# Optimization experiments

Measured on AMD Instinct MI355X. Metric: run time of the kernel, lower is better.

## Reference

```python
"""Hybrid bidirectional encoder trunk: DEPTH layers of parallel head groups (grouped-query attention with qk-RMSNorm and 2-D axial rotary | differential attention with partial rotary), dense SwiGLU FFN, adaLN shift/scale/gate conditioning, and a final conditioned RMSNorm.
The same parameter arrays are applied to two request groups.
Inputs: x_prompt (BATCH, SEQ, D_MODEL), x_sample (DEC_BATCH, DEC_SEQ, D_MODEL), c_prompt (BATCH, D_MODEL), c_sample (DEC_BATCH, D_MODEL); per-layer weights stacked on a leading DEPTH axis.
Outputs: (y_prompt (BATCH, SEQ, D_MODEL), y_sample (DEC_BATCH, DEC_SEQ, D_MODEL)).
"""
import math
import jax, jax.numpy as jnp
from jax import lax

D_MODEL = 1024
BATCH = 2
SEQ = 16384
DEPTH = 2
DEC_BATCH = 1
DEC_SEQ = 16384

HEAD_DIM = 64
A_HEADS = 8
A_KV_HEADS = 2
A_GROUP = A_HEADS // A_KV_HEADS
B_HEADS = 4
B_V_DIM = 2 * HEAD_DIM
A_WIDTH = A_HEADS * HEAD_DIM
B_WIDTH = B_HEADS * B_V_DIM
MIX_WIDTH = A_WIDTH + B_WIDTH
A_Q = A_HEADS * HEAD_DIM
A_KV = A_KV_HEADS * HEAD_DIM
B_QK = B_HEADS * 2 * HEAD_DIM
B_V = B_HEADS * B_V_DIM
IN_WIDTH = A_Q + 2 * A_KV + 2 * B_QK + B_V
SPLIT_POINTS = (A_Q, A_Q + A_KV, A_Q + 2 * A_KV, A_Q + 2 * A_KV + B_QK, A_Q + 2 * A_KV + 2 * B_QK)
D_FF = -(-8 * D_MODEL // (3 * 256)) * 256
GRID_W = 64
AXIAL_THETA = 10000.0
ROPE_THETA = 500000.0
PARTIAL_ROT = HEAD_DIM // 4
Q_BLOCK = 128
NORM_EPS = 1e-6


def rms_norm(x, g):
    xf = x.astype(jnp.float32)
    y = xf * lax.rsqrt(jnp.mean(xf * xf, axis=-1, keepdims=True) + NORM_EPS)
    return (y * g.astype(jnp.float32)).astype(x.dtype)


def rope_tables(pos, dim, theta):
    inv = 1.0 / (theta ** (jnp.arange(0, dim, 2, dtype=jnp.float32) / dim))
    ang = pos.astype(jnp.float32)[:, None] * inv[None, :]
    return (jnp.cos(ang), jnp.sin(ang))


def rotate(x, cos, sin):
    half = x.shape[-1] // 2
    xf = x.astype(jnp.float32)
    x1, x2 = xf[..., :half], xf[..., half:]
    c = cos[:, None, :]
    s = sin[:, None, :]
    return jnp.concatenate([x1 * c - x2 * s, x1 * s + x2 * c], axis=-1).astype(x.dtype)


def axial_rope(x, tabs):
    cos_r, sin_r, cos_c, sin_c = tabs
    half = HEAD_DIM // 2
    return jnp.concatenate([rotate(x[..., :half], cos_r, sin_r), rotate(x[..., half:], cos_c, sin_c)], axis=-1)


def partial_rope(x, cos, sin):
    return jnp.concatenate([rotate(x[..., :PARTIAL_ROT], cos, sin), x[..., PARTIAL_ROT:]], axis=-1)


def sweep_query_blocks(fn, qs):
    b, s = qs[0].shape[:2]
    nb = s // Q_BLOCK
    blocks = tuple(jnp.moveaxis(q.reshape((b, nb, Q_BLOCK) + q.shape[2:]), 1, 0) for q in qs)
    out = lax.map(fn, blocks)
    out = jnp.moveaxis(out, 0, 1)
    return out.reshape((b, s) + out.shape[3:])


def gqa_attention(q, k, v):
    scale = HEAD_DIM ** -0.5

    def block(qs):
        (qb,) = qs
        sc = jnp.einsum("bqkgd,bskd->bkgqs", qb, k).astype(jnp.float32) * scale
        p = jax.nn.softmax(sc, axis=-1).astype(v.dtype)
        return jnp.einsum("bkgqs,bskd->bqkgd", p, v)

    return sweep_query_blocks(block, (q,))


def diff_attention(q1, q2, k1, k2, v, lam):
    scale = HEAD_DIM ** -0.5

    def block(qs):
        q1b, q2b = qs
        s1 = jnp.einsum("bqhd,bshd->bhqs", q1b, k1).astype(jnp.float32) * scale
        s2 = jnp.einsum("bqhd,bshd->bhqs", q2b, k2).astype(jnp.float32) * scale
        p = (jax.nn.softmax(s1, axis=-1) - lam * jax.nn.softmax(s2, axis=-1)).astype(v.dtype)
        return jnp.einsum("bhqs,bshe->bqhe", p, v)

    return sweep_query_blocks(block, (q1, q2))


def encoder_layer(x, c_act, tabs_axial, tabs_partial, layer_idx, w_ada, b_ada, g_mix, w_in, g_q_a, g_k_a,
                  lam_q1, lam_k1, lam_q2, lam_k2, g_subln, w_out, g_ffn, w_gate_up, w_down):
    b, s, _ = x.shape
    mod = (c_act @ w_ada + b_ada)[:, None, :]
    sh1, sc1, gt1, sh2, sc2, gt2 = jnp.split(mod, 6, axis=-1)

    h = rms_norm(x, g_mix) * (1.0 + sc1) + sh1
    proj = h @ w_in
    qa, ka, va, qb, kb, vb = jnp.split(proj, SPLIT_POINTS, axis=-1)

    qa = axial_rope(rms_norm(qa.reshape(b, s, A_HEADS, HEAD_DIM), g_q_a), tabs_axial)
    qa = qa.reshape(b, s, A_KV_HEADS, A_GROUP, HEAD_DIM)
    ka = axial_rope(rms_norm(ka.reshape(b, s, A_KV_HEADS, HEAD_DIM), g_k_a), tabs_axial)
    va = va.reshape(b, s, A_KV_HEADS, HEAD_DIM)
    o_a = gqa_attention(qa, ka, va).reshape(b, s, A_WIDTH)

    cos_p, sin_p = tabs_partial
    qb = partial_rope(qb.reshape(b, s, B_HEADS * 2, HEAD_DIM), cos_p, sin_p).reshape(b, s, B_HEADS, 2, HEAD_DIM)
    kb = partial_rope(kb.reshape(b, s, B_HEADS * 2, HEAD_DIM), cos_p, sin_p).reshape(b, s, B_HEADS, 2, HEAD_DIM)
    vb = vb.reshape(b, s, B_HEADS, B_V_DIM)
    lam_init = 0.8 - 0.6 * math.exp(-0.3 * layer_idx)
    lam = (jnp.exp(jnp.sum(lam_q1.astype(jnp.float32) * lam_k1.astype(jnp.float32)))
           - jnp.exp(jnp.sum(lam_q2.astype(jnp.float32) * lam_k2.astype(jnp.float32))) + lam_init)
    o_b = diff_attention(qb[..., 0, :], qb[..., 1, :], kb[..., 0, :], kb[..., 1, :], vb, lam)
    o_b = (rms_norm(o_b, g_subln) * (1.0 - lam_init)).reshape(b, s, B_WIDTH)

    mixed = jnp.concatenate([o_a, o_b], axis=-1) @ w_out
    x = x + gt1 * mixed

    h = rms_norm(x, g_ffn) * (1.0 + sc2) + sh2
    gate, up = jnp.split(h @ w_gate_up, 2, axis=-1)
    x = x + gt2 * ((jax.nn.silu(gate) * up) @ w_down)
    return x


def run_trunk(x, c, w_ada, b_ada, g_mix, w_in, g_q_a, g_k_a, lam_q1, lam_k1, lam_q2, lam_k2, g_subln,
              w_out, g_ffn, w_gate_up, w_down, w_ada_final, b_ada_final, g_final):
    n = x.shape[1]
    rows = n // GRID_W
    row_idx = jnp.repeat(jnp.arange(rows), GRID_W)
    col_idx = jnp.tile(jnp.arange(GRID_W), rows)
    tabs_axial = rope_tables(row_idx, HEAD_DIM // 2, AXIAL_THETA) + rope_tables(col_idx, HEAD_DIM // 2, AXIAL_THETA)
    tabs_partial = rope_tables(jnp.arange(n), PARTIAL_ROT, ROPE_THETA)
    c_act = jax.nn.silu(c)
    for l in range(DEPTH):
        x = encoder_layer(x, c_act, tabs_axial, tabs_partial, l, w_ada[l], b_ada[l], g_mix[l], w_in[l],
                          g_q_a[l], g_k_a[l], lam_q1[l], lam_k1[l], lam_q2[l], lam_k2[l], g_subln[l],
                          w_out[l], g_ffn[l], w_gate_up[l], w_down[l])
    mod = (c_act @ w_ada_final + b_ada_final)[:, None, :]
    shift, scale = jnp.split(mod, 2, axis=-1)
    return rms_norm(x, g_final) * (1.0 + scale) + shift


def setup_inputs(seed: int = 0) -> dict:
    key = jax.random.key(seed)
    ks = jax.random.split(key, 24)
    f32 = jnp.float32
    nrm = lambda k, shape, s: jax.random.normal(k, shape, f32) * s
    return {
        "x_prompt": nrm(ks[0], (BATCH, SEQ, D_MODEL), 1.0),
        "x_sample": nrm(ks[1], (DEC_BATCH, DEC_SEQ, D_MODEL), 1.0),
        "c_prompt": nrm(ks[2], (BATCH, D_MODEL), 1.0),
        "c_sample": nrm(ks[3], (DEC_BATCH, D_MODEL), 1.0),
        "w_ada": nrm(ks[4], (DEPTH, D_MODEL, 6 * D_MODEL), 0.5 * D_MODEL ** -0.5),
        "b_ada": nrm(ks[5], (DEPTH, 6 * D_MODEL), 0.02),
        "g_mix": 1.0 + nrm(ks[6], (DEPTH, D_MODEL), 0.05),
        "w_in": nrm(ks[7], (DEPTH, D_MODEL, IN_WIDTH), D_MODEL ** -0.5),
        "g_q_a": 1.0 + nrm(ks[8], (DEPTH, HEAD_DIM), 0.05),
        "g_k_a": 1.0 + nrm(ks[9], (DEPTH, HEAD_DIM), 0.05),
        "lam_q1": nrm(ks[10], (DEPTH, HEAD_DIM), 0.1),
        "lam_k1": nrm(ks[11], (DEPTH, HEAD_DIM), 0.1),
        "lam_q2": nrm(ks[12], (DEPTH, HEAD_DIM), 0.1),
        "lam_k2": nrm(ks[13], (DEPTH, HEAD_DIM), 0.1),
        "g_subln": 1.0 + nrm(ks[14], (DEPTH, B_V_DIM), 0.05),
        "w_out": nrm(ks[15], (DEPTH, MIX_WIDTH, D_MODEL), MIX_WIDTH ** -0.5),
        "g_ffn": 1.0 + nrm(ks[16], (DEPTH, D_MODEL), 0.05),
        "w_gate_up": nrm(ks[17], (DEPTH, D_MODEL, 2 * D_FF), D_MODEL ** -0.5),
        "w_down": nrm(ks[18], (DEPTH, D_FF, D_MODEL), D_FF ** -0.5),
        "w_ada_final": nrm(ks[19], (D_MODEL, 2 * D_MODEL), 0.5 * D_MODEL ** -0.5),
        "b_ada_final": nrm(ks[20], (2 * D_MODEL,), 0.02),
        "g_final": 1.0 + nrm(ks[21], (D_MODEL,), 0.05),
    }


def reference(x_prompt, x_sample, c_prompt, c_sample, w_ada, b_ada, g_mix, w_in, g_q_a, g_k_a,
              lam_q1, lam_k1, lam_q2, lam_k2, g_subln, w_out, g_ffn, w_gate_up, w_down,
              w_ada_final, b_ada_final, g_final):
    y_prompt = run_trunk(x_prompt, c_prompt, w_ada, b_ada, g_mix, w_in, g_q_a, g_k_a, lam_q1, lam_k1,
                         lam_q2, lam_k2, g_subln, w_out, g_ffn, w_gate_up, w_down,
                         w_ada_final, b_ada_final, g_final)
    y_sample = run_trunk(x_sample, c_sample, w_ada, b_ada, g_mix, w_in, g_q_a, g_k_a, lam_q1, lam_k1,
                         lam_q2, lam_k2, g_subln, w_out, g_ffn, w_gate_up, w_down,
                         w_ada_final, b_ada_final, g_final)
    return (y_prompt, y_sample)
```

## Files before the change

### kernel.hip

```cpp
#include <hip/hip_runtime.h>
#include <hip/hip_cooperative_groups.h>
#include <cstdio>
#include <cstdint>
#include <cmath>
namespace cg = cooperative_groups;
namespace pg8 {
#define PG8_LAS __attribute__((address_space(3)))
typedef unsigned short bf16_t;
typedef short bf16x8 __attribute__((ext_vector_type(8)));
typedef float f32x4 __attribute__((ext_vector_type(4)));
typedef unsigned u32x4 __attribute__((ext_vector_type(4)));
constexpr int BM = 256, BK = 64, HALF = 128, HTB = HALF * BK * 2  , STAGE_BYTES = 8 * HTB, NXCD = 8, WGM = 8;

__host__ __device__ __forceinline__ int lds_byte(int r, int c) { const int st = (r >> 4) * 2 + (c >> 5), rr = r & 15, cc = c & 31, ob = rr * 64 + cc * 2; return st * 1024 + (ob ^ (((ob >> 9) & 1) << 5)); }
__host__ __device__ __forceinline__ void stage_rc(int b, int& R, int& C) { const int st = b / 1024, sb = b % 1024, swz = sb ^ (((sb >> 9) & 1) << 5); R = (st >> 1) * 16 + swz / 64; C = (st & 1) * 32 + (swz % 64) / 2; }
__host__ __device__ __forceinline__ int perm32(int rho) { const int n = rho >> 4, i = rho & 15; return 8 * (i >> 2) + 4 * n + (i & 3); }

struct Unit { int pm, pn; };
struct Gemm { const bf16_t* A; const bf16_t* Bt; int M, N, K; };

struct StaticOrder {
    int nM, nN, nwg, G, c;
    __host__ __device__ void init(int M, int N, int G_, int c_) { nM = M / BM; nN = N / BM; nwg = nM * nN; G = G_; c = c_; }
    __host__ __device__ bool next(int i, Unit& u) const {
        const long L = (long)i * G + c; if (L >= nwg) return false;
        int wgid = (int)L; { const int q = nwg / NXCD, r = nwg % NXCD, xcd = wgid % NXCD, off = wgid / NXCD; wgid = (xcd < r ? xcd * (q + 1) : r * (q + 1) + (xcd - r) * q) + off; }
        const int nig = WGM * nN, gid = wgid / nig, fm = gid * WGM, gsz = (nM - fm) < WGM ? (nM - fm) : WGM;
        u.pm = fm + ((wgid % nig) % gsz); u.pn = (wgid % nig) / gsz; return true;
    }
    __device__ __forceinline__ void a_ready(const Unit&) const {}
    __device__ __forceinline__ void done(const Unit&) const {}
};

__device__ __forceinline__ unsigned cvt_pk_bf16(float lo, float hi) { unsigned r; asm volatile("v_cvt_pk_bf16_f32 %0, %1, %2" : "=v"(r) : "v"(lo), "v"(hi)); return r; }
typedef float f32x2 __attribute__((ext_vector_type(2)));
struct EpiProj {
    static constexpr bool PERM = true, AFTER_DRAIN = false;
    bf16_t* O; int ldc; int pn_lo, pn_hi; float sc;
    __device__ __forceinline__ void operator()(const f32x4 (&acc)[2][2][4][2], const Unit& u, int wr, int wc, int fr, int fq) const {
        const int row0 = u.pm * BM + wr * 64 + fr; const int col0 = u.pn * BM + wc * 32 + 8 * fq;
        const float s = (u.pn >= pn_lo && u.pn < pn_hi) ? sc : 1.f;
#pragma unroll
        for (int ai = 0; ai < 2; ++ai)
#pragma unroll
            for (int m = 0; m < 4; ++m) { bf16_t* rowp = O + (size_t)(row0 + ai * HALF + m * 16) * ldc + col0;
#pragma unroll
                for (int bj = 0; bj < 2; ++bj) { const f32x4 v0 = acc[ai][bj][m][0] * s, v1 = acc[ai][bj][m][1] * s;
                    u32x4 w; w.x = cvt_pk_bf16(v0[0], v0[1]); w.y = cvt_pk_bf16(v0[2], v0[3]); w.z = cvt_pk_bf16(v1[0], v1[1]); w.w = cvt_pk_bf16(v1[2], v1[3]);
                    *(u32x4*)(rowp + bj * HALF) = w; } }
    }
};
struct EpiSwiGLU {
    static constexpr bool PERM = true, AFTER_DRAIN = false;
    bf16_t* H; int ldh;
    static __device__ __forceinline__ float sg(float g, float u) { return g * u * __builtin_amdgcn_rcpf(1.0f + __builtin_amdgcn_exp2f(-1.4426950408889634f * g)); }
    __device__ __forceinline__ void operator()(const f32x4 (&acc)[2][2][4][2], const Unit& u, int wr, int wc, int fr, int fq) const {
        const int row0 = u.pm * BM + wr * 64 + fr; const int col0 = u.pn * HALF + wc * 32 + 8 * fq;
#pragma unroll
        for (int ai = 0; ai < 2; ++ai)
#pragma unroll
            for (int m = 0; m < 4; ++m) { bf16_t* rowp = H + (size_t)(row0 + ai * HALF + m * 16) * ldh + col0;
                const f32x4 g0 = acc[ai][0][m][0], g1 = acc[ai][0][m][1], u0 = acc[ai][1][m][0], u1 = acc[ai][1][m][1];
                u32x4 w; w.x = cvt_pk_bf16(sg(g0[0], u0[0]), sg(g0[1], u0[1])); w.y = cvt_pk_bf16(sg(g0[2], u0[2]), sg(g0[3], u0[3]));
                w.z = cvt_pk_bf16(sg(g1[0], u1[0]), sg(g1[1], u1[1])); w.w = cvt_pk_bf16(sg(g1[2], u1[2]), sg(g1[3], u1[3]));
                *(u32x4*)rowp = w; }
    }
};
struct EpiResGate {
    static constexpr bool PERM = false, AFTER_DRAIN = false;
    const float* base0; const float* base1; float* out; const float* gate; int gstride;
    __device__ __forceinline__ void operator()(const f32x4 (&acc)[2][2][4][2], const Unit& u, int wr, int wc, int fr, int fq) const {
        const int r0 = u.pm * BM; const int b = r0 >> 14;
        const float* bp = (r0 < 32768) ? base0 : base1 - (size_t)32768 * 1024;
        const float* gp = gate + (size_t)b * gstride;
        const int col0 = u.pn * BM + wc * 32 + 4 * fq;
        f32x4 gv[2][2];
#pragma unroll
        for (int bj = 0; bj < 2; ++bj)
#pragma unroll
            for (int n = 0; n < 2; ++n) gv[bj][n] = *(const f32x4*)(gp + col0 + bj * HALF + n * 16);
#pragma unroll
        for (int ai = 0; ai < 2; ++ai)
#pragma unroll
            for (int m = 0; m < 4; ++m) { const size_t off = (size_t)(r0 + ai * HALF + wr * 64 + m * 16 + fr) * 1024 + col0;
#pragma unroll
                for (int bj = 0; bj < 2; ++bj)
#pragma unroll
                    for (int n = 0; n < 2; ++n) { const f32x4 bs = *(const f32x4*)(bp + off + bj * HALF + n * 16);
                        *(f32x4*)(out + off + bj * HALF + n * 16) = bs + gv[bj][n] * acc[ai][bj][m][n]; } }
    }
};
template <class Epi, class Sched, bool ALIGN_EPI = false, bool SP2 = false>
__device__ __forceinline__ void gemm_phase(PG8_LAS unsigned char* lds, const Gemm g, const Sched& S, const Epi& E) {
    int tid_ = threadIdx.x; asm volatile("" : "+v"(tid_));
    const int tid = tid_, wid = __builtin_amdgcn_readfirstlane(tid >> 6), lane = tid & 63, wr = wid >> 2, wc = wid & 3, fr = lane & 15, fq = lane >> 4;
    const int K = g.K, nt = K / BK;
    unsigned voffA[2], voffB[2];
#pragma unroll
    for (int i = 0; i < 2; ++i) { int R, C; stage_rc(tid * 16 + i * 8192, R, C); const int Rb = Epi::PERM ? ((R & ~31) + perm32(R & 31)) : R;
        voffA[i] = (unsigned)(R * K + C) * 2u; voffB[i] = (unsigned)(Rb * K + C) * 2u; }
    const size_t kstep = (size_t)(BK * 2);
    const size_t hstep = (size_t)HALF * K * 2;
    const size_t tstep = 2 * hstep;
    const unsigned ldsw = (unsigned)wid * 1024u;
    const int aoff = lds_byte(wr * 64 + fr, fq * 8), boff = lds_byte(wc * 32 + fr, fq * 8);
#define PG8_SA(b, h) (((b) * 2 + (h)) * HTB)
#define PG8_SB(b, h) ((4 + (b) * 2 + (h)) * HTB)
#define PG8_STAGE(bufoff, gbase, voff) do { _Pragma("unroll") for (int _i = 0; _i < 2; ++_i) \
        __builtin_amdgcn_global_load_lds((const unsigned*)((const char*)(gbase) + (voff)[_i]), (PG8_LAS unsigned*)(lds + (bufoff) + ldsw + _i * 8192), 16, 0, 0); } while (0)
#define PG8_LDA(dst, b, h) do { _Pragma("unroll") for (int m = 0; m < 4; ++m) _Pragma("unroll") for (int k = 0; k < 2; ++k) dst[m][k] = *(const PG8_LAS bf16x8*)(lds + PG8_SA(b, h) + aoff + m * 2048 + k * 1024); } while (0)
#define PG8_LDB(dst, b, h) do { _Pragma("unroll") for (int n = 0; n < 2; ++n) _Pragma("unroll") for (int k = 0; k < 2; ++k) dst[n][k] = *(const PG8_LAS bf16x8*)(lds + PG8_SB(b, h) + boff + n * 2048 + k * 1024); } while (0)
#define PG8_MMA(ai, bj, At, Bt) do { __builtin_amdgcn_s_setprio(1); _Pragma("unroll") for (int m = 0; m < 4; ++m) _Pragma("unroll") for (int n = 0; n < 2; ++n) _Pragma("unroll") for (int k = 0; k < 2; ++k) \
// ... 542 lines not shown
  asm volatile("s_waitcnt lgkmcnt(0)\n\ts_barrier":::"memory");
  #undef DMA_K
  #undef DMA_V
  #undef VSL
  #undef CMASK
  #undef START
  #undef RESC
  #undef ROT
}
constexpr int ATTN_LDS_BYTES=LDS_BYTES;
#undef SBAR
#undef WAIT_BAR
}
constexpr int DM = 1024, SEQL = 16384, NSEQ = 3, MROWS = NSEQ * SEQL;
constexpr int DEPTH = 2, INW = 2304, DFF = 2816, GU = 2 * DFF, ADA = 6 * DM;
constexpr float NORM_EPS = 1e-6f;
constexpr size_t MiB = 1u << 20;
constexpr size_t WS_TAB = 0;
constexpr size_t WS_TP = WS_TAB, WS_TR = WS_TAB + 1 * MiB, WS_TC = WS_TR + 32768;
constexpr size_t WS_MOD = 2 * MiB;
constexpr size_t WS_MODF = WS_MOD + (size_t)DEPTH * 3 * ADA * 4;
constexpr size_t WS_GUARD = 3 * MiB;
constexpr size_t WS_BAR = 3 * MiB + 65536;
constexpr size_t WS_W = 4 * MiB;
constexpr size_t W_IN_E = (size_t)INW * DM, W_OUT_E = (size_t)DM * DM, W_GU_E = (size_t)GU * DM, W_DN_E = (size_t)DM * DFF;
constexpr size_t W_LAYER_E = W_IN_E + W_OUT_E + W_GU_E + W_DN_E;
constexpr size_t WS_XN = 52 * MiB;
constexpr size_t WS_PROJ = 148 * MiB;
constexpr size_t WS_MIX = 364 * MiB;
constexpr size_t WS_HID = WS_PROJ;
constexpr size_t WS_END = 460 * MiB;
static_assert(WS_W + DEPTH * W_LAYER_E * 2 <= WS_XN, "weights fit");
static_assert(WS_HID + (size_t)MROWS * DFF * 2 <= WS_END, "hid fits");
constexpr int LDS_BYTES = 147456;

#define GAS __attribute__((address_space(1)))
#define LAS __attribute__((address_space(3)))
typedef unsigned short bf16;
typedef unsigned v4u __attribute__((ext_vector_type(4)));
typedef unsigned v2u __attribute__((ext_vector_type(2)));
typedef float f32x4 __attribute__((ext_vector_type(4)));
typedef float f32x2 __attribute__((ext_vector_type(2)));
#define LDS_WAIT() asm volatile("s_waitcnt lgkmcnt(0)" ::: "memory")
__device__ __forceinline__ unsigned f2bf(float f) { unsigned u = __builtin_bit_cast(unsigned, f); return (u + 0x7fffu + ((u >> 16) & 1u)) >> 16; }
__device__ __forceinline__ unsigned pk2(float lo, float hi) { return f2bf(lo) | (f2bf(hi) << 16); }
__device__ __forceinline__ float bf2f(unsigned short b) { return __builtin_bit_cast(float, (unsigned)b << 16); }
// ... 30 lines not shown
        LAS float* red = (LAS float*)(F.lds + 131072);
        const float* cp = a.in[2]; const float* cs = a.in[3];
        for (int it = blockIdx.x; it < 224; it += F.G) {
            const float* W; const float* bias; float* dst; int N, n0;
            if (it < 192) { const int l = it / 96; n0 = (it % 96) * 64; N = ADA; W = a.in[4] + (size_t)l * DM * ADA; bias = a.in[5] + l * ADA; dst = (float*)(ws + WS_MOD) + (size_t)l * 3 * ADA; }
            else { n0 = (it - 192) * 64; N = 2 * DM; W = a.in[19]; bias = a.in[20]; dst = (float*)(ws + WS_MODF); }
            float a0 = 0.f, a1 = 0.f, a2 = 0.f;
            const int kb = F.wave * 128;
#pragma unroll 8
            for (int kk = 0; kk < 128; ++kk) { const int k = kb + kk; const float wv = W[(size_t)k * N + n0 + F.lane];
                a0 += silu_f(cp[k]) * wv; a1 += silu_f(cp[DM + k]) * wv; a2 += silu_f(cs[k]) * wv; }
            red[(F.wave * 3 + 0) * 64 + F.lane] = a0; red[(F.wave * 3 + 1) * 64 + F.lane] = a1; red[(F.wave * 3 + 2) * 64 + F.lane] = a2;
            __syncthreads();
            if (F.tid < 192) { const int b = F.tid >> 6, ln = F.tid & 63; float s = bias[n0 + ln];
#pragma unroll
                for (int w = 0; w < 8; ++w) s += red[(w * 3 + b) * 64 + ln];
                dst[(size_t)b * N + n0 + ln] = s; }
            __syncthreads();
        }
    }
    {
        const int gt = blockIdx.x * 512 + F.tid, NT = F.G * 512;
        if (gt < 2 * DEPTH) ((unsigned*)(ws + WS_GUARD))[gt] = 0u;
        f32x2* TP = (f32x2*)(ws + WS_TP); f32x2* TR = (f32x2*)(ws + WS_TR); f32x2* TC = (f32x2*)(ws + WS_TC);
        for (int e = gt; e < SEQL * 8 + 256 * 16 + 64 * 16; e += NT) {
            float ang; f32x2* dst;
            if (e < SEQL * 8) { ang = (float)(e >> 3) * a.invP[e & 7]; dst = TP + e; }
            else if (e < SEQL * 8 + 4096) { const int q = e - SEQL * 8; ang = (float)(q >> 4) * a.invA[q & 15]; dst = TR + q; }
            else { const int q = e - SEQL * 8 - 4096; ang = (float)(q >> 4) * a.invA[q & 15]; dst = TC + q; }
            double rev = (double)ang * 0.15915494309189535; rev -= __builtin_rint(rev);
            const float fr = (float)rev;
            *dst = (f32x2){__builtin_amdgcn_cosf(fr), __builtin_amdgcn_sinf(fr)};
        }
    }
    {
        LAS float* scr = (LAS float*)(F.lds + F.wave * 16384);
        constexpr int I_IN = (DM / 64) * (INW / 32), I_OUT = (DM / 64) * (DM / 32), I_GU = (DM / 64) * (GU / 32), I_DN = (DFF / 64) * (DM / 32);
        constexpr int I_L = I_IN + I_OUT + I_GU + I_DN;
        for (int it = F.gw; it < DEPTH * I_L; it += F.NGW) {
            const int l = it / I_L; int r = it % I_L;
            bf16* wl = (bf16*)(ws + WS_W) + (size_t)l * W_LAYER_E;
            if (r < I_IN) { const int nblk = INW / 32, kb = r / nblk, nb = r % nblk; p0_transpose_item(a.in[7] + (size_t)l * DM * INW, DM, INW, wl, 64 * kb, 32 * nb, 32 * nb, scr, F.lane); continue; } r -= I_IN;
            if (r < I_OUT) { const int nblk = DM / 32, kb = r / nblk, nb = r % nblk; p0_transpose_item(a.in[15] + (size_t)l * DM * DM, DM, DM, wl + W_IN_E, 64 * kb, 32 * nb, 32 * nb, scr, F.lane); continue; } r -= I_OUT;
            if (r < I_GU) { const int nblk = GU / 32, kb = r / nblk, nb = r % nblk; const int n0 = 32 * nb; const int half = n0 >= DFF ? 1 : 0, j = n0 - half * DFF;
                p0_transpose_item(a.in[17] + (size_t)l * DM * GU, DM, GU, wl + W_IN_E + W_OUT_E, 64 * kb, n0, 256 * (j >> 7) + 128 * half + (j & 127), scr, F.lane); continue; } r -= I_GU;
            { const int nblk = DM / 32, kb = r / nblk, nb = r % nblk; p0_transpose_item(a.in[18] + (size_t)l * DFF * DM, DFF, DM, wl + W_IN_E + W_OUT_E + W_GU_E, 64 * kb, 32 * nb, 32 * nb, scr, F.lane); }
// ... 1 lines not shown
    }
}

constexpr int RB = 4;
__device__ __forceinline__ void e_norm_mod(const Frame& F, const float* x0, const float* x1, const float* g, const float* modl, int off_sh, int off_sc, bf16* XN) {
    for (int m0 = F.gw; m0 < MROWS; m0 += F.NGW * RB) {
        f32x4 v[RB][4];
#pragma unroll
        for (int r = 0; r < RB; ++r) { const int m = m0 + r * F.NGW; if (m < MROWS) { const f32x4* xr = (const f32x4*)xrow(x0, x1, m) + F.lane;
#pragma unroll
            for (int j = 0; j < 4; ++j) v[r][j] = xr[64 * j]; } }
#pragma unroll
        for (int r = 0; r < RB; ++r) { const int m = m0 + r * F.NGW; if (m < MROWS) { const int b = m >> 14; float s2 = 0.f;
#pragma unroll
            for (int j = 0; j < 4; ++j) s2 += (v[r][j].x * v[r][j].x + v[r][j].y * v[r][j].y) + (v[r][j].z * v[r][j].z + v[r][j].w * v[r][j].w);
            const float rstd = __builtin_amdgcn_rsqf(wave_sum(s2, F.lane) * (1.f / DM) + NORM_EPS);
            const f32x4* gp = (const f32x4*)g + F.lane; const f32x4* scp = (const f32x4*)(modl + b * ADA + off_sc) + F.lane; const f32x4* shp = (const f32x4*)(modl + b * ADA + off_sh) + F.lane;
            unsigned long long* o8 = (unsigned long long*)(XN + (size_t)m * DM) + F.lane;
#pragma unroll
            for (int j = 0; j < 4; ++j) { const f32x4 o = v[r][j] * rstd * gp[64 * j] * (1.0f + scp[64 * j]) + shp[64 * j];
                o8[64 * j] = (unsigned long long)pk2(o.x, o.y) | ((unsigned long long)pk2(o.z, o.w) << 32); } } }
    }
}
__device__ __forceinline__ void e_final(const Frame& F, float* out, const float* g, const float* modf) {
    for (int m0 = F.gw; m0 < MROWS; m0 += F.NGW * RB) {
        f32x4 v[RB][4];
#pragma unroll
        for (int r = 0; r < RB; ++r) { const int m = m0 + r * F.NGW; if (m < MROWS) { const f32x4* xr = (const f32x4*)(out + (size_t)m * DM) + F.lane;
#pragma unroll
            for (int j = 0; j < 4; ++j) v[r][j] = xr[64 * j]; } }
#pragma unroll
        for (int r = 0; r < RB; ++r) { const int m = m0 + r * F.NGW; if (m < MROWS) { const int b = m >> 14; float s2 = 0.f;
#pragma unroll
            for (int j = 0; j < 4; ++j) s2 += (v[r][j].x * v[r][j].x + v[r][j].y * v[r][j].y) + (v[r][j].z * v[r][j].z + v[r][j].w * v[r][j].w);
            const float rstd = __builtin_amdgcn_rsqf(wave_sum(s2, F.lane) * (1.f / DM) + NORM_EPS);
            f32x4* xr = (f32x4*)(out + (size_t)m * DM) + F.lane;
            const f32x4* gp = (const f32x4*)g + F.lane; const f32x4* shp = (const f32x4*)(modf + b * 2 * DM) + F.lane; const f32x4* scp = (const f32x4*)(modf + b * 2 * DM + DM) + F.lane;
#pragma unroll
            for (int j = 0; j < 4; ++j) xr[64 * j] = v[r][j] * rstd * gp[64 * j] * (1.0f + scp[64 * j]) + shp[64 * j]; } }
    }
}
__device__ __forceinline__ float sq8(v4u w) { float s = 0.f;
#pragma unroll
    for (int i = 0; i < 4; ++i) { const float lo = __builtin_bit_cast(float, w[i] << 16), hi = __builtin_bit_cast(float, w[i] & 0xffff0000u); s += lo * lo + hi * hi; }
    return s; }
__device__ __forceinline__ void e_qk_fix(const Frame& F, bf16* PROJ, const float* gq, const float* gk, const f32x2* TP, const f32x2* TR, const f32x2* TC, float C2, unsigned* guard) {
// ... 63 lines not shown
}
#define RLX_AGENT __ATOMIC_RELAXED, __HIP_MEMORY_SCOPE_AGENT
#define XB_TMO      128
#define XB_XCNT(j)  (256  + 64 * (j))
#define XB_XSUB(j)  (1280 + 64 * (j))
#define XB_XGEN(j)  (2304 + 64 * (j))
#define XB_TOP      3328
#define XB_TOPGEN   3392
#define XCD_BAR_WORDS 3456
#define XB_SPIN_CAP (1u << 18)

__device__ __forceinline__ unsigned xb_ld(unsigned* p)              { return __hip_atomic_load(p, __ATOMIC_RELAXED, __HIP_MEMORY_SCOPE_AGENT); }
__device__ __forceinline__ unsigned xb_add(unsigned* p, unsigned v) { return __hip_atomic_fetch_add(p, v, __ATOMIC_RELAXED, __HIP_MEMORY_SCOPE_AGENT); }
__device__ __forceinline__ unsigned xb_xcc_id() { return (unsigned)__builtin_amdgcn_s_getreg((3 << 11) | 20) & 0xFu; }
#define XB_SPIN(cond, bar) do { unsigned _sp = 0; while (cond) { __builtin_amdgcn_s_sleep(1); \
    if ((++_sp & 255u) == 0u) { if (xb_ld(&(bar)[XB_TMO])) break; if (_sp > XB_SPIN_CAP) { atomicAdd(&(bar)[XB_TMO], 1u); break; } } } } while (0)

struct XcdBarrier {
    unsigned* bar; unsigned x;
    volatile LAS unsigned* st;
};

__device__ __forceinline__ XcdBarrier xcd_barrier_post(unsigned* bar, volatile LAS unsigned* st) {
    XcdBarrier b; b.bar = bar; b.x = xb_xcc_id(); b.st = st;
    if (threadIdx.x == 0) (void)xb_add(&bar[XB_XCNT(b.x)], 1u);
    return b;
}
__device__ __forceinline__ void xcd_barrier_complete(unsigned* bar, unsigned x, unsigned& nloc, unsigned& nx) {
    const unsigned G = gridDim.x * gridDim.y * gridDim.z;
    unsigned sum, cnt, mine, sp = 0u;
    for (;;) {
        sum = 0u; cnt = 0u; mine = 0u;
#pragma unroll
        for (unsigned j = 0; j < 16; ++j) { const unsigned c = xb_ld(&bar[XB_XCNT(j)]); sum += c; cnt += (c > 0u) ? 1u : 0u; mine = (j == x) ? c : mine; }
        if (sum == G) break;
        __builtin_amdgcn_s_sleep(1);
        if ((++sp & 255u) == 0u) { if (xb_ld(&bar[XB_TMO])) break; if (sp > XB_SPIN_CAP) { atomicAdd(&bar[XB_TMO], 1u); break; } }
    }
    nloc = mine > 0u ? mine : 1u; nx = cnt > 0u ? cnt : 1u;
}

__device__ __forceinline__ void xcd_barrier(const XcdBarrier& b) {
    asm volatile("s_waitcnt vmcnt(0)" ::: "memory");
    __syncthreads();
    if (threadIdx.x == 0) {
        unsigned* bar = b.bar;
        __builtin_amdgcn_s_waitcnt(0);
        unsigned nloc = b.st[0], nx = b.st[1];
        if (nloc == 0u) { xcd_barrier_complete(bar, b.x, nloc, nx); b.st[0] = nloc; b.st[1] = nx; }
        const unsigned old = xb_add(&bar[XB_XSUB(b.x)], 1u);
        const unsigned gen = old / nloc;
        if (old + 1u == (gen + 1u) * nloc) {
            __builtin_amdgcn_fence(__ATOMIC_RELEASE, "agent");
            asm volatile("s_waitcnt vmcnt(0)" ::: "memory");
            const unsigned og = xb_add(&bar[XB_TOP], 1u);
            const unsigned tg = og / nx;
            if (og + 1u == (tg + 1u) * nx) xb_add(&bar[XB_TOPGEN], 1u);
            else XB_SPIN(xb_ld(&bar[XB_TOPGEN]) == tg, bar);
            __builtin_amdgcn_fence(__ATOMIC_ACQUIRE, "agent");
            xb_add(&bar[XB_XGEN(b.x)], 1u);
            asm volatile("s_waitcnt vmcnt(0)" ::: "memory");
        } else {
            XB_SPIN(xb_ld(&bar[XB_XGEN(b.x)]) == gen, bar);
            __builtin_amdgcn_fence(__ATOMIC_ACQUIRE, "agent");
            asm volatile("s_waitcnt vmcnt(0)" ::: "memory");
        }
    }
    __syncthreads();
}
constexpr float ATT_C2 = 0.125f * 1.4426950408889634f;
constexpr int ATT_UNITS = NSEQ * 8 * 64;
template <bool FA, bool FB> __device__ __forceinline__ void attn_phase_all(const Frame& F, char* lds, const bf16* PROJ, bf16* MIX, bf16* O2) {
    const int G = F.G, bx = blockIdx.x;
    const bool xs = (G % 8 == 0) && (ATT_UNITS % 8 == 0);
    const int cx = xs ? G / 8 : G, per = xs ? ATT_UNITS / 8 : ATT_UNITS, ubase = xs ? (bx % 8) * per : 0, j = xs ? bx / 8 : bx;
    for (int q = j; q < per; q += cx) {
        const int u = ubase + q; const int qb = u & 63, bh = u >> 6, b = bh >> 3, hd = bh & 7;
        const attn_body::bf16* P = (const attn_body::bf16*)PROJ + (size_t)b * SEQL * INW;
        attn_body::attn_unit<8, FA>(qb, P + 64 * hd, P + 512 + 64 * (hd >> 2), P + 640 + 64 * (hd >> 2), (attn_body::bf16*)(MIX + (size_t)b * SEQL * DM + 64 * hd), DM, lds);
    }
    for (int q = j; q < per; q += cx) {
        const int u = ubase + q; const int qb = u & 63, bh = u >> 6, b = bh >> 3, e = bh & 7, h = e >> 1, s = e & 1;
        const attn_bfat::bf16* P = (const attn_bfat::bf16*)PROJ + (size_t)b * SEQL * INW;
        bf16* Ob = s == 0 ? MIX + (size_t)b * SEQL * DM + 512 + 128 * h : O2 + (size_t)b * SEQL * 512 + 128 * h;
        attn_bfat::attn_unit<8, FB>(qb, P + 768 + 128 * h + 64 * s, P + 1280 + 128 * h + 64 * s, P + 1792 + 128 * h, (attn_bfat::bf16*)Ob, s == 0 ? DM : 512, lds);
    }
}

__global__ void __launch_bounds__(512, 2) mk_fwd(Args args) {
    extern __shared__ __attribute__((aligned(16))) unsigned char lds[];
    cg::grid_group grid = cg::this_grid();
    volatile LAS unsigned* bst = (volatile LAS unsigned*)((LAS unsigned char*)lds + (LDS_BYTES - 64));
    if (threadIdx.x < 2) bst[threadIdx.x] = 0u;
    __syncthreads();
    const XcdBarrier xbar = xcd_barrier_post((unsigned*)(args.ws + WS_BAR), bst);
#define GSYNC() xcd_barrier(xbar)
    Frame F;
    F.lds = (LAS unsigned char*)lds; F.tid = threadIdx.x; F.lane = F.tid & 63; F.wave = __builtin_amdgcn_readfirstlane(F.tid >> 6);
    F.G = gridDim.x; F.gw = blockIdx.x * 8 + F.wave; F.NGW = F.G * 8;
    unsigned char* ws = args.ws;
    const float* xp = args.in[0]; const float* xsm = args.in[1]; float* out = args.out;
    bf16* XN = (bf16*)(ws + WS_XN); bf16* O2 = (bf16*)(ws + WS_XN); bf16* PROJ = (bf16*)(ws + WS_PROJ); bf16* MIX = (bf16*)(ws + WS_MIX); bf16* HID = (bf16*)(ws + WS_HID);
    const float* MOD = (const float*)(ws + WS_MOD); const float* MODF = (const float*)(ws + WS_MODF);
    const f32x2* TP = (const f32x2*)(ws + WS_TP); const f32x2* TR = (const f32x2*)(ws + WS_TR); const f32x2* TC = (const f32x2*)(ws + WS_TC);

#define REFRESH() do { int t_ = threadIdx.x; asm volatile("" : "+v"(t_)); F.tid = t_; F.lane = t_ & 63; F.wave = __builtin_amdgcn_readfirstlane(t_ >> 6); F.gw = blockIdx.x * 8 + F.wave; } while (0)
    p0_prologue(F, args);
    grid.sync();
#pragma unroll 1
    for (int l = 0; l < DEPTH; ++l) {
        const float* x0 = l == 0 ? xp : out; const float* x1 = l == 0 ? xsm : out + (size_t)2 * SEQL * DM;
        const float* modl = MOD + (size_t)l * 3 * ADA;
        const bf16* wl = (const bf16*)(ws + WS_W) + (size_t)l * W_LAYER_E;
        REFRESH(); e_norm_mod(F, x0, x1, args.in[6] + l * DM, modl, 0, DM, XN);
        GSYNC();
        { pg8::Gemm g{XN, wl, MROWS, INW, DM}; pg8::StaticOrder S; S.init(MROWS, INW, F.G, (int)blockIdx.x);
          pg8::EpiProj E{PROJ, INW, 3, 5, ATT_C2};
          pg8::gemm_phase<pg8::EpiProj, pg8::StaticOrder, true, true>(F.lds, g, S, E); }
        GSYNC();
        REFRESH(); e_qk_fix(F, PROJ, args.in[8] + l * 64, args.in[9] + l * 64, TP, TR, TC, ATT_C2, (unsigned*)(ws + WS_GUARD) + 2 * l);
        GSYNC();
        {
          int t_ = threadIdx.x; asm volatile("" : "+v"(t_));
          float ga = fabsf(args.in[8][l * 64 + (t_ & 63)]), gb = fabsf(args.in[9][l * 64 + (t_ & 63)]);
#pragma unroll
          for (int o = 1; o < 64; o <<= 1) { ga = fmaxf(ga, shx(ga, t_ & 63, o)); gb = fmaxf(gb, shx(gb, t_ & 63, o)); }
          const bool fa = __builtin_amdgcn_readfirstlane((int)(64.5f * ga * gb * ATT_C2 <= 48.f)) != 0;
          const unsigned* gw_ = (const unsigned*)(ws + WS_GUARD) + 2 * l;
          const float q2 = __builtin_bit_cast(float, __hip_atomic_load(gw_, __ATOMIC_RELAXED, __HIP_MEMORY_SCOPE_AGENT)), k2 = __builtin_bit_cast(float, __hip_atomic_load(gw_ + 1, __ATOMIC_RELAXED, __HIP_MEMORY_SCOPE_AGENT));
          const bool fb = __builtin_amdgcn_readfirstlane((int)(q2 * k2 <= 48.f * 48.f)) != 0;
          if (fa && fb) attn_phase_all<true, true>(F, (char*)lds, PROJ, MIX, O2);
          else if (fa) attn_phase_all<true, false>(F, (char*)lds, PROJ, MIX, O2);
          else if (fb) attn_phase_all<false, true>(F, (char*)lds, PROJ, MIX, O2);
          else attn_phase_all<false, false>(F, (char*)lds, PROJ, MIX, O2); }
        GSYNC();
        REFRESH(); e_diff_combine(F, MIX, O2, args.in[10] + l * 64, args.in[11] + l * 64, args.in[12] + l * 64, args.in[13] + l * 64, args.in[14] + l * 128, args.lam_init[l]);
        GSYNC();
        { pg8::Gemm g{MIX, wl + W_IN_E, MROWS, DM, DM}; pg8::StaticOrder S; S.init(MROWS, DM, F.G, (int)blockIdx.x);
          pg8::EpiResGate E{x0, x1, out, modl + 2 * DM, ADA};
          pg8::gemm_phase<pg8::EpiResGate, pg8::StaticOrder, true, true>(F.lds, g, S, E); }
        GSYNC();
        REFRESH(); e_norm_mod(F, out, out + (size_t)2 * SEQL * DM, args.in[16] + l * DM, modl, 3 * DM, 4 * DM, XN);
        GSYNC();
        { pg8::Gemm g{XN, wl + W_IN_E + W_OUT_E, MROWS, GU, DM}; pg8::StaticOrder S; S.init(MROWS, GU, F.G, (int)blockIdx.x);
          pg8::EpiSwiGLU E{HID, DFF};
          pg8::gemm_phase<pg8::EpiSwiGLU, pg8::StaticOrder, true, true>(F.lds, g, S, E); }
        GSYNC();
        { pg8::Gemm g{HID, wl + W_IN_E + W_OUT_E + W_GU_E, MROWS, DM, DFF}; pg8::StaticOrder S; S.init(MROWS, DM, F.G, (int)blockIdx.x);
          pg8::EpiResGate E{out, out + (size_t)2 * SEQL * DM, out, modl + 5 * DM, ADA};
          pg8::gemm_phase<pg8::EpiResGate, pg8::StaticOrder, true, true>(F.lds, g, S, E); }
        GSYNC();
    }
    REFRESH(); e_final(F, out, args.in[21], MODF);
}

extern "C" void kernel_launch(void* const* d_in, const int* in_sizes, int n_in, void* d_out, int out_size, void* d_ws, size_t ws_size, hipStream_t stream) {
    static int grid = 0;
    if (grid == 0) {
        if (n_in != 22 || out_size != MROWS * DM || ws_size < WS_END) { fprintf(stderr, "kernel_launch: unexpected shapes (n_in %d, out %d, ws %zu)\n", n_in, out_size, ws_size); grid = -1; return; }
        int dev = 0, cus = 0, per_cu = 0;
        if (hipGetDevice(&dev) != hipSuccess || hipDeviceGetAttribute(&cus, hipDeviceAttributeMultiprocessorCount, dev) != hipSuccess) { grid = -1; return; }
        if (hipFuncSetAttribute((const void*)mk_fwd, hipFuncAttributeMaxDynamicSharedMemorySize, LDS_BYTES) != hipSuccess) { fprintf(stderr, "kernel_launch: hipFuncSetAttribute failed\n"); grid = -1; return; }
        if (hipOccupancyMaxActiveBlocksPerMultiprocessor(&per_cu, (const void*)mk_fwd, 512, LDS_BYTES) != hipSuccess || per_cu < 1) { fprintf(stderr, "kernel_launch: occupancy query says %d\n", per_cu); per_cu = 1; }
        (void)hipGetLastError();
        grid = cus * per_cu;
    }
    if (grid < 0) return;
    if (hipMemsetAsync((char*)d_ws + WS_BAR, 0, 16384, stream) != hipSuccess) { fprintf(stderr, "kernel_launch: memset failed\n"); return; }
    Args a{};
    for (int i = 0; i < 22; ++i) a.in[i] = (const float*)d_in[i];
    a.out = (float*)d_out; a.ws = (unsigned char*)d_ws;
    for (int i = 0; i < 16; ++i) a.invA[i] = 1.0f / powf(10000.0f, (float)(2 * i) / 32.0f);
    for (int i = 0; i < 8; ++i) a.invP[i] = 1.0f / powf(500000.0f, (float)(2 * i) / 16.0f);
// ... 6 lines not shown
```

Baseline: 10.84 ms.

## Fuse adaLN RMSNorm into residual GEMM epilogues via deferred row-scale and shift GEMV

Removes the standalone norm-modulate passes and their grid syncs. The residual-gate GEMM epilogue now writes the scaled (un-normalised) bf16 activation and atomically accumulates per-row sums of squares. The following projection or SwiGLU GEMM applies the rsqrt row scale and a precomputed shift·W bias term in its epilogue. The shift contributions are computed once by a new GEMV prologue phase. It adds atomics and extra epilogue loads, and it changes numerics because bf16 rounding now happens before normalisation.

After: 10.75 ms. No clear change (-0.9%).

```diff
diff --git a/kernel.hip b/kernel.hip
--- a/kernel.hip
+++ b/kernel.hip
@@ -36,31 +36,45 @@
 typedef float f32x2 __attribute__((ext_vector_type(2)));
 struct EpiProj {
     static constexpr bool PERM = true, AFTER_DRAIN = false;
-    bf16_t* O; int ldc; int pn_lo, pn_hi; float sc;
+    bf16_t* O; int ldc; int pn_lo, pn_hi; float sc; const float* ss; const float* shw; int shstride;
     __device__ __forceinline__ void operator()(const f32x4 (&acc)[2][2][4][2], const Unit& u, int wr, int wc, int fr, int fq) const {
         const int row0 = u.pm * BM + wr * 64 + fr; const int col0 = u.pn * BM + wc * 32 + 8 * fq;
         const float s = (u.pn >= pn_lo && u.pn < pn_hi) ? sc : 1.f;
+        const float* sp = shw + (size_t)((u.pm * BM) >> 14) * shstride + col0;
+        f32x4 sv[2][2];
+#pragma unroll
+        for (int bj = 0; bj < 2; ++bj)
+#pragma unroll
+            for (int n = 0; n < 2; ++n) sv[bj][n] = *(const f32x4*)(sp + bj * HALF + 4 * n) * s;
 #pragma unroll
         for (int ai = 0; ai < 2; ++ai)
 #pragma unroll
-            for (int m = 0; m < 4; ++m) { bf16_t* rowp = O + (size_t)(row0 + ai * HALF + m * 16) * ldc + col0;
-#pragma unroll
-                for (int bj = 0; bj < 2; ++bj) { const f32x4 v0 = acc[ai][bj][m][0] * s, v1 = acc[ai][bj][m][1] * s;
+            for (int m = 0; m < 4; ++m) { const int row = row0 + ai * HALF + m * 16; bf16_t* rowp = O + (size_t)row * ldc + col0;
+                const float rs = __builtin_amdgcn_rsqf(ss[row] * (1.f / 1024.f) + 1e-6f) * s;
+#pragma unroll
+                for (int bj = 0; bj < 2; ++bj) { const f32x4 v0 = acc[ai][bj][m][0] * rs + sv[bj][0], v1 = acc[ai][bj][m][1] * rs + sv[bj][1];
                     u32x4 w; w.x = cvt_pk_bf16(v0[0], v0[1]); w.y = cvt_pk_bf16(v0[2], v0[3]); w.z = cvt_pk_bf16(v1[0], v1[1]); w.w = cvt_pk_bf16(v1[2], v1[3]);
                     *(u32x4*)(rowp + bj * HALF) = w; } }
     }
 };
 struct EpiSwiGLU {
     static constexpr bool PERM = true, AFTER_DRAIN = false;
-    bf16_t* H; int ldh;
+    bf16_t* H; int ldh; const float* ss; const float* shw; int shstride;
     static __device__ __forceinline__ float sg(float g, float u) { return g * u * __builtin_amdgcn_rcpf(1.0f + __builtin_amdgcn_exp2f(-1.4426950408889634f * g)); }
     __device__ __forceinline__ void operator()(const f32x4 (&acc)[2][2][4][2], const Unit& u, int wr, int wc, int fr, int fq) const {
         const int row0 = u.pm * BM + wr * 64 + fr; const int col0 = u.pn * HALF + wc * 32 + 8 * fq;
+        const float* sp = shw + (size_t)((u.pm * BM) >> 14) * shstride + u.pn * BM + wc * 32 + 8 * fq;
+        f32x4 sv[2][2];
+#pragma unroll
+        for (int bj = 0; bj < 2; ++bj)
+#pragma unroll
+            for (int n = 0; n < 2; ++n) sv[bj][n] = *(const f32x4*)(sp + bj * HALF + 4 * n);
 #pragma unroll
         for (int ai = 0; ai < 2; ++ai)
 #pragma unroll
-            for (int m = 0; m < 4; ++m) { bf16_t* rowp = H + (size_t)(row0 + ai * HALF + m * 16) * ldh + col0;
-                const f32x4 g0 = acc[ai][0][m][0], g1 = acc[ai][0][m][1], u0 = acc[ai][1][m][0], u1 = acc[ai][1][m][1];
+            for (int m = 0; m < 4; ++m) { const int row = row0 + ai * HALF + m * 16; bf16_t* rowp = H + (size_t)row * ldh + col0;
+                const float rs = __builtin_amdgcn_rsqf(ss[row] * (1.f / 1024.f) + 1e-6f);
+                const f32x4 g0 = acc[ai][0][m][0] * rs + sv[0][0], g1 = acc[ai][0][m][1] * rs + sv[0][1], u0 = acc[ai][1][m][0] * rs + sv[1][0], u1 = acc[ai][1][m][1] * rs + sv[1][1];
                 u32x4 w; w.x = cvt_pk_bf16(sg(g0[0], u0[0]), sg(g0[1], u0[1])); w.y = cvt_pk_bf16(sg(g0[2], u0[2]), sg(g0[3], u0[3]));
                 w.z = cvt_pk_bf16(sg(g1[0], u1[0]), sg(g1[1], u1[1])); w.w = cvt_pk_bf16(sg(g1[2], u1[2]), sg(g1[3], u1[3]));
                 *(u32x4*)rowp = w; }
@@ -88,6 +102,40 @@
 #pragma unroll
                     for (int n = 0; n < 2; ++n) { const f32x4 bs = *(const f32x4*)(bp + off + bj * HALF + n * 16);
                         *(f32x4*)(out + off + bj * HALF + n * 16) = bs + gv[bj][n] * acc[ai][bj][m][n]; } }
+    }
+};
+struct EpiResGateNorm {
+    static constexpr bool PERM = false, AFTER_DRAIN = false;
+    const float* base0; const float* base1; float* out; const float* gate; int gstride; bf16_t* xn; const float* g; const float* scl; float* ss;
+    __device__ __forceinline__ void operator()(const f32x4 (&acc)[2][2][4][2], const Unit& u, int wr, int wc, int fr, int fq) const {
+        const int r0 = u.pm * BM; const int b = r0 >> 14;
+        const float* bp = (r0 < 32768) ? base0 : base1 - (size_t)32768 * 1024;
+        const float* gp = gate + (size_t)b * gstride; const float* sp = scl + (size_t)b * gstride;
+        const int col0 = u.pn * BM + wc * 32 + 4 * fq; const int lane = fq * 16 + fr;
+        f32x4 gv[2][2], wv[2][2];
+#pragma unroll
+        for (int bj = 0; bj < 2; ++bj)
+#pragma unroll
+            for (int n = 0; n < 2; ++n) { gv[bj][n] = *(const f32x4*)(gp + col0 + bj * HALF + n * 16);
+                wv[bj][n] = *(const f32x4*)(g + col0 + bj * HALF + n * 16) * (*(const f32x4*)(sp + col0 + bj * HALF + n * 16) + 1.0f); }
+#pragma unroll
+        for (int ai = 0; ai < 2; ++ai)
+#pragma unroll
+            for (int m = 0; m < 4; ++m) { const int row = r0 + ai * HALF + wr * 64 + m * 16 + fr; const size_t off = (size_t)row * 1024 + col0; float q = 0.f;
+#pragma unroll
+                for (int bj = 0; bj < 2; ++bj)
+#pragma unroll
+                    for (int n = 0; n < 2; ++n) { const f32x4 bs = *(const f32x4*)(bp + off + bj * HALF + n * 16);
+                        const f32x4 o = bs + gv[bj][n] * acc[ai][bj][m][n];
+                        *(f32x4*)(out + off + bj * HALF + n * 16) = o;
+                        q += (o[0] * o[0] + o[1] * o[1]) + (o[2] * o[2] + o[3] * o[3]);
+                        const f32x4 y = o * wv[bj][n];
+                        typedef unsigned u32x2_t __attribute__((ext_vector_type(2)));
+                        u32x2_t w; w.x = cvt_pk_bf16(y[0], y[1]); w.y = cvt_pk_bf16(y[2], y[3]);
+                        *(u32x2_t*)(xn + off + bj * HALF + n * 16) = w; }
+                q += __builtin_bit_cast(float, __builtin_amdgcn_ds_bpermute((lane ^ 16) << 2, __builtin_bit_cast(int, q)));
+                q += __builtin_bit_cast(float, __builtin_amdgcn_ds_bpermute((lane ^ 32) << 2, __builtin_bit_cast(int, q)));
+                if (fq == 0) atomicAdd(ss + row, q); }
     }
 };
 template <class Epi, class Sched, bool ALIGN_EPI = false, bool SP2 = false>
@@ -676,6 +724,9 @@
 constexpr size_t WS_MODF = WS_MOD + (size_t)DEPTH * 3 * ADA * 4;
 constexpr size_t WS_GUARD = 3 * MiB;
 constexpr size_t WS_BAR = 3 * MiB + 65536;
+constexpr size_t WS_SS = 3 * MiB + 131072;
+constexpr size_t WS_SHW1 = 2 * MiB + 262144;
+constexpr size_t WS_SHW2 = 2 * MiB + 393216;
 constexpr size_t WS_W = 4 * MiB;
 constexpr size_t W_IN_E = (size_t)INW * DM, W_OUT_E = (size_t)DM * DM, W_GU_E = (size_t)GU * DM, W_DN_E = (size_t)DM * DFF;
 constexpr size_t W_LAYER_E = W_IN_E + W_OUT_E + W_GU_E + W_DN_E;
@@ -752,6 +803,7 @@
     {
         const int gt = blockIdx.x * 512 + F.tid, NT = F.G * 512;
         if (gt < 2 * DEPTH) ((unsigned*)(ws + WS_GUARD))[gt] = 0u;
+        for (int e = gt; e < 4 * MROWS / 4; e += NT) ((f32x4*)(ws + WS_SS))[e] = (f32x4){0.f, 0.f, 0.f, 0.f};
         f32x2* TP = (f32x2*)(ws + WS_TP); f32x2* TR = (f32x2*)(ws + WS_TR); f32x2* TC = (f32x2*)(ws + WS_TC);
         for (int e = gt; e < SEQL * 8 + 256 * 16 + 64 * 16; e += NT) {
             float ang; f32x2* dst;
@@ -799,6 +851,44 @@
                 o8[64 * j] = (unsigned long long)pk2(o.x, o.y) | ((unsigned long long)pk2(o.z, o.w) << 32); } } }
     }
 }
+__device__ __forceinline__ void e_scale_ss(const Frame& F, const float* x0, const float* x1, const float* g, const float* modl, int off_sc, bf16* XN, float* ss) {
+    for (int m0 = F.gw; m0 < MROWS; m0 += F.NGW * RB) {
+        f32x4 v[RB][4];
+#pragma unroll
+        for (int r = 0; r < RB; ++r) { const int m = m0 + r * F.NGW; if (m < MROWS) { const f32x4* xr = (const f32x4*)xrow(x0, x1, m) + F.lane;
+#pragma unroll
+            for (int j = 0; j < 4; ++j) v[r][j] = xr[64 * j]; } }
+#pragma unroll
+        for (int r = 0; r < RB; ++r) { const int m = m0 + r * F.NGW; if (m < MROWS) { const int b = m >> 14; float s2 = 0.f;
+#pragma unroll
+            for (int j = 0; j < 4; ++j) s2 += (v[r][j].x * v[r][j].x + v[r][j].y * v[r][j].y) + (v[r][j].z * v[r][j].z + v[r][j].w * v[r][j].w);
+            s2 = wave_sum(s2, F.lane); if (F.lane == 0) ss[m] = s2;
+            const f32x4* gp = (const f32x4*)g + F.lane; const f32x4* scp = (const f32x4*)(modl + b * ADA + off_sc) + F.lane;
+            unsigned long long* o8 = (unsigned long long*)(XN + (size_t)m * DM) + F.lane;
+#pragma unroll
+            for (int j = 0; j < 4; ++j) { const f32x4 o = v[r][j] * gp[64 * j] * (1.0f + scp[64 * j]);
+                o8[64 * j] = (unsigned long long)pk2(o.x, o.y) | ((unsigned long long)pk2(o.z, o.w) << 32); } } }
+    }
+}
+__device__ __forceinline__ void e_shift_gemv(const Frame& F, unsigned char* ws) {
+    const float* MOD = (const float*)(ws + WS_MOD);
+    for (int T = F.gw; T < DEPTH * (INW + GU); T += F.NGW) {
+        const int l = T / (INW + GU); int r = T % (INW + GU);
+        const bf16* wl = (const bf16*)(ws + WS_W) + (size_t)l * W_LAYER_E; const bf16* wrow; const float* sh; float* dst; int dstride;
+        if (r < INW) { wrow = wl + (size_t)r * DM; sh = MOD + (size_t)l * 3 * ADA; dst = (float*)(ws + WS_SHW1) + (size_t)l * 3 * INW + r; dstride = INW; }
+        else { r -= INW; wrow = wl + W_IN_E + W_OUT_E + (size_t)r * DM; sh = MOD + (size_t)l * 3 * ADA + 3 * DM; dst = (float*)(ws + WS_SHW2) + (size_t)l * 3 * GU + r; dstride = GU; }
+        const v4u w0 = *((const v4u*)wrow + 2 * F.lane), w1 = *((const v4u*)wrow + 2 * F.lane + 1);
+        float wf[16];
+#pragma unroll
+        for (int i = 0; i < 4; ++i) { wf[2 * i] = __builtin_bit_cast(float, w0[i] << 16); wf[2 * i + 1] = __builtin_bit_cast(float, w0[i] & 0xffff0000u);
+            wf[8 + 2 * i] = __builtin_bit_cast(float, w1[i] << 16); wf[8 + 2 * i + 1] = __builtin_bit_cast(float, w1[i] & 0xffff0000u); }
+#pragma unroll
+        for (int b = 0; b < 3; ++b) { const f32x4* sp = (const f32x4*)(sh + (size_t)b * ADA) + 4 * F.lane; float a = 0.f;
+#pragma unroll
+            for (int i = 0; i < 4; ++i) { const f32x4 sv = sp[i]; a += (sv.x * wf[4 * i] + sv.y * wf[4 * i + 1]) + (sv.z * wf[4 * i + 2] + sv.w * wf[4 * i + 3]); }
+            a = wave_sum(a, F.lane); if (F.lane == 0) dst[(size_t)b * dstride] = a; }
+    }
+}
 __device__ __forceinline__ void e_final(const Frame& F, float* out, const float* g, const float* modf) {
     for (int m0 = F.gw; m0 < MROWS; m0 += F.NGW * RB) {
         f32x4 v[RB][4];
@@ -908,7 +998,7 @@
 };
 
 __device__ __forceinline__ XcdBarrier xcd_barrier_post(unsigned* bar, volatile LAS unsigned* st) {
-    XcdBarrier b; b.bar = bar; b.x = xb_xcc_id(); b.st = st;
+    XcdBarrier b; b.bar = bar; b.x = (unsigned)__builtin_amdgcn_readfirstlane((int)xb_xcc_id()); b.st = st;
     if (threadIdx.x == 0) (void)xb_add(&bar[XB_XCNT(b.x)], 1u);
     return b;
 }
@@ -931,10 +1021,11 @@
     __syncthreads();
     if (threadIdx.x == 0) {
         unsigned* bar = b.bar;
+        unsigned bx = b.x; asm volatile("" : "+s"(bx));
         __builtin_amdgcn_s_waitcnt(0);
         unsigned nloc = b.st[0], nx = b.st[1];
-        if (nloc == 0u) { xcd_barrier_complete(bar, b.x, nloc, nx); b.st[0] = nloc; b.st[1] = nx; }
-        const unsigned old = xb_add(&bar[XB_XSUB(b.x)], 1u);
+        if (nloc == 0u) { xcd_barrier_complete(bar, bx, nloc, nx); b.st[0] = nloc; b.st[1] = nx; }
+        const unsigned old = xb_add(&bar[XB_XSUB(bx)], 1u);
         const unsigned gen = old / nloc;
         if (old + 1u == (gen + 1u) * nloc) {
             __builtin_amdgcn_fence(__ATOMIC_RELEASE, "agent");
@@ -944,10 +1035,10 @@
             if (og + 1u == (tg + 1u) * nx) xb_add(&bar[XB_TOPGEN], 1u);
             else XB_SPIN(xb_ld(&bar[XB_TOPGEN]) == tg, bar);
             __builtin_amdgcn_fence(__ATOMIC_ACQUIRE, "agent");
-            xb_add(&bar[XB_XGEN(b.x)], 1u);
+            xb_add(&bar[XB_XGEN(bx)], 1u);
             asm volatile("s_waitcnt vmcnt(0)" ::: "memory");
         } else {
-            XB_SPIN(xb_ld(&bar[XB_XGEN(b.x)]) == gen, bar);
+            XB_SPIN(xb_ld(&bar[XB_XGEN(bx)]) == gen, bar);
             __builtin_amdgcn_fence(__ATOMIC_ACQUIRE, "agent");
             asm volatile("s_waitcnt vmcnt(0)" ::: "memory");
         }
@@ -993,15 +1084,17 @@
 #define REFRESH() do { int t_ = threadIdx.x; asm volatile("" : "+v"(t_)); F.tid = t_; F.lane = t_ & 63; F.wave = __builtin_amdgcn_readfirstlane(t_ >> 6); F.gw = blockIdx.x * 8 + F.wave; } while (0)
     p0_prologue(F, args);
     grid.sync();
+    float* SS = (float*)(ws + WS_SS);
+    REFRESH(); e_scale_ss(F, xp, xsm, args.in[6], MOD, DM, XN, SS);
+    e_shift_gemv(F, ws);
+    GSYNC();
 #pragma unroll 1
     for (int l = 0; l < DEPTH; ++l) {
         const float* x0 = l == 0 ? xp : out; const float* x1 = l == 0 ? xsm : out + (size_t)2 * SEQL * DM;
         const float* modl = MOD + (size_t)l * 3 * ADA;
         const bf16* wl = (const bf16*)(ws + WS_W) + (size_t)l * W_LAYER_E;
-        REFRESH(); e_norm_mod(F, x0, x1, args.in[6] + l * DM, modl, 0, DM, XN);
-        GSYNC();
         { pg8::Gemm g{XN, wl, MROWS, INW, DM}; pg8::StaticOrder S; S.init(MROWS, INW, F.G, (int)blockIdx.x);
-          pg8::EpiProj E{PROJ, INW, 3, 5, ATT_C2};
+          pg8::EpiProj E{PROJ, INW, 3, 5, ATT_C2, SS + (size_t)(2 * l) * MROWS, (const float*)(ws + WS_SHW1) + (size_t)l * 3 * INW, INW};
           pg8::gemm_phase<pg8::EpiProj, pg8::StaticOrder, true, true>(F.lds, g, S, E); }
         GSYNC();
         REFRESH(); e_qk_fix(F, PROJ, args.in[8] + l * 64, args.in[9] + l * 64, TP, TR, TC, ATT_C2, (unsigned*)(ws + WS_GUARD) + 2 * l);
@@ -1023,18 +1116,18 @@
         REFRESH(); e_diff_combine(F, MIX, O2, args.in[10] + l * 64, args.in[11] + l * 64, args.in[12] + l * 64, args.in[13] + l * 64, args.in[14] + l * 128, args.lam_init[l]);
         GSYNC();
         { pg8::Gemm g{MIX, wl + W_IN_E, MROWS, DM, DM}; pg8::StaticOrder S; S.init(MROWS, DM, F.G, (int)blockIdx.x);
-          pg8::EpiResGate E{x0, x1, out, modl + 2 * DM, ADA};
-          pg8::gemm_phase<pg8::EpiResGate, pg8::StaticOrder, true, true>(F.lds, g, S, E); }
-        GSYNC();
-        REFRESH(); e_norm_mod(F, out, out + (size_t)2 * SEQL * DM, args.in[16] + l * DM, modl, 3 * DM, 4 * DM, XN);
+          pg8::EpiResGateNorm E{x0, x1, out, modl + 2 * DM, ADA, XN, args.in[16] + l * DM, modl + 4 * DM, SS + (size_t)(2 * l + 1) * MROWS};
+          pg8::gemm_phase<pg8::EpiResGateNorm, pg8::StaticOrder, true, true>(F.lds, g, S, E); }
         GSYNC();
         { pg8::Gemm g{XN, wl + W_IN_E + W_OUT_E, MROWS, GU, DM}; pg8::StaticOrder S; S.init(MROWS, GU, F.G, (int)blockIdx.x);
-          pg8::EpiSwiGLU E{HID, DFF};
+          pg8::EpiSwiGLU E{HID, DFF, SS + (size_t)(2 * l + 1) * MROWS, (const float*)(ws + WS_SHW2) + (size_t)l * 3 * GU, GU};
           pg8::gemm_phase<pg8::EpiSwiGLU, pg8::StaticOrder, true, true>(F.lds, g, S, E); }
         GSYNC();
         { pg8::Gemm g{HID, wl + W_IN_E + W_OUT_E + W_GU_E, MROWS, DM, DFF}; pg8::StaticOrder S; S.init(MROWS, DM, F.G, (int)blockIdx.x);
-          pg8::EpiResGate E{out, out + (size_t)2 * SEQL * DM, out, modl + 5 * DM, ADA};
-          pg8::gemm_phase<pg8::EpiResGate, pg8::StaticOrder, true, true>(F.lds, g, S, E); }
+          if (l + 1 < DEPTH) { pg8::EpiResGateNorm E{out, out + (size_t)2 * SEQL * DM, out, modl + 5 * DM, ADA, XN, args.in[6] + (l + 1) * DM, modl + 3 * ADA + DM, SS + (size_t)(2 * l + 2) * MROWS};
+              pg8::gemm_phase<pg8::EpiResGateNorm, pg8::StaticOrder, true, true>(F.lds, g, S, E); }
+          else { pg8::EpiResGate E{out, out + (size_t)2 * SEQL * DM, out, modl + 5 * DM, ADA};
+              pg8::gemm_phase<pg8::EpiResGate, pg8::StaticOrder, true, true>(F.lds, g, S, E); } }
         GSYNC();
     }
     REFRESH(); e_final(F, out, args.in[21], MODF);
```
